# Kernel tuning notes

Hardware: AMD Instinct MI355X
Metric: run time of the kernel (lower is better)

Reference implementation:

```python
import math
import jax
import jax.numpy as jnp
from jax import lax

D_MODEL = 1024
BATCH = 8
SEQ = 2048
DEPTH = 2

CTX_LEN = 256
GRID_W = 64
EPS = 1e-6
N_MOD = 6

SSD_HEADS = 16
SSD_HEAD_DIM = 64
SSD_WIDTH = SSD_HEADS * SSD_HEAD_DIM
SSD_GROUPS = 4
SSD_STATE = 128
SSD_CONV = 3
SSD_CHUNK = 128
SSD_BC_WIDTH = SSD_GROUPS * SSD_STATE
SSD_CONV_CH = SSD_WIDTH + 2 * SSD_BC_WIDTH
SSD_DT_MIN = 1e-3
SSD_DT_MAX = 1e-1

ATT_HEADS = 8
ATT_HEAD_DIM = 64
ATT_V_DIM = 2 * ATT_HEAD_DIM
ATT_QK_WIDTH = ATT_HEADS * 2 * ATT_HEAD_DIM
ATT_WIDTH = ATT_HEADS * ATT_V_DIM
ATT_SCALE = ATT_HEAD_DIM ** -0.5
Q_BLOCK = 128
ROPE_BASE = 10000.0
ROPE_PAIRS = ATT_HEAD_DIM // 4

N_BRANCH = 2
D_FF = 2816
FFN_CONV = 3

IN_SIZES = (SSD_WIDTH, SSD_CONV_CH, 2 * SSD_HEADS, ATT_QK_WIDTH, ATT_QK_WIDTH, ATT_WIDTH, N_BRANCH * D_MODEL)
IN_WIDTH = SSD_WIDTH + SSD_CONV_CH + 2 * SSD_HEADS + 2 * ATT_QK_WIDTH + ATT_WIDTH + N_BRANCH * D_MODEL


def rmsnorm(x, w):
    xf = x.astype(jnp.float32)
    y = xf * lax.rsqrt(jnp.mean(xf * xf, axis=-1, keepdims=True) + EPS)
    return (y * w.astype(jnp.float32)).astype(x.dtype)


def modulate(h, shift, scale):
    return h * (1.0 + scale) + shift


def dwconv_centred(x, w, b):
    k_w = w.shape[0]
    pad = k_w // 2
    n = x.shape[1]
    xp = jnp.pad(x, ((0, 0), (pad, pad), (0, 0)))
    y = xp[:, 0:n] * w[0]
    for k in range(1, k_w):
        y = y + xp[:, k:k + n] * w[k]
    return y + b


def split_in(u):
    points = []
    acc = 0
    for s in IN_SIZES[:-1]:
        acc += s
        points.append(acc)
    return jnp.split(u, points, axis=-1)


def segsum(a):
    t = a.shape[-1]
    cs = jnp.cumsum(a, axis=-1)
    diff = cs[..., :, None] - cs[..., None, :]
    mask = jnp.tril(jnp.ones((t, t), dtype=bool))
    return jnp.where(mask, diff, -jnp.inf)


def ssd_scan(xs, dt, a_head, b_mat, c_mat, h0):
    bsz, n, n_heads, p = xs.shape
    g, s_dim = b_mat.shape[-2:]
    r = n_heads // g
    nc = n // SSD_CHUNK
    xd = (xs * dt[..., None]).reshape(bsz, nc, SSD_CHUNK, g, r, p)
    a = (dt * a_head).reshape(bsz, nc, SSD_CHUNK, g, r).transpose(0, 3, 4, 1, 2)
    a_cs = jnp.cumsum(a, axis=-1)
    bc = b_mat.reshape(bsz, nc, SSD_CHUNK, g, s_dim)
    cc = c_mat.reshape(bsz, nc, SSD_CHUNK, g, s_dim)
    cb = jnp.einsum('bclgn,bcsgn->bgcls', cc, bc)
    decay_in = jnp.exp(segsum(a))
    y_diag = jnp.einsum('bgcls,bgrcls,bcsgrp->bclgrp', cb, decay_in, xd)
    decay_to_end = jnp.exp(a_cs[..., -1:] - a_cs)
    states = jnp.einsum('bclgn,bgrcl,bclgrp->bcgrpn', bc, decay_to_end, xd)
    states = jnp.concatenate([h0.reshape(bsz, 1, g, r, p, s_dim).astype(states.dtype), states], axis=1)
    chunk_tot = jnp.pad(a_cs[..., -1], ((0, 0), (0, 0), (0, 0), (1, 0)))
    decay_chunk = jnp.exp(segsum(chunk_tot))
    states = jnp.einsum('bgrzc,bcgrpn->bzgrpn', decay_chunk, states)
    h_in, h_last = states[:, :-1], states[:, -1]
    y_off = jnp.einsum('bclgn,bcgrpn,bgrcl->bclgrp', cc, h_in, jnp.exp(a_cs))
    y = (y_diag + y_off).reshape(bsz, n, n_heads, p)
    return y, h_last.reshape(bsz, n_heads, p, s_dim)


def ssd_branch(xbc_l, dt_raw_l, z_l, xbc_c, dt_raw_c, z_c, conv_w, conv_b, a_log, dt_bias, d_skip, norm_w, with_ctx):
    a_dir = -jnp.exp(a_log.astype(jnp.float32))
    dt_b = dt_bias.astype(jnp.float32)

    def prep(xbc, dt_raw):
        bsz, n, _ = xbc.shape
        xbc = jax.nn.silu(dwconv_centred(xbc, conv_w, conv_b))
        xs, b_mat, c_mat = jnp.split(xbc, [SSD_WIDTH, SSD_WIDTH + SSD_BC_WIDTH], axis=-1)
        xs = xs.reshape(bsz, n, SSD_HEADS, SSD_HEAD_DIM)
        b_mat = b_mat.reshape(bsz, n, SSD_GROUPS, SSD_STATE)
        c_mat = c_mat.reshape(bsz, n, SSD_GROUPS, SSD_STATE)
        dt = jax.nn.softplus(dt_raw.astype(jnp.float32).reshape(bsz, n, 2, SSD_HEADS) + dt_b)
        return xs, b_mat, c_mat, dt

    def flip(t):
        return jnp.flip(t, axis=1)

    xs_c, b_c, c_c, dt_c = prep(xbc_c, dt_raw_c)
    xs_l, b_l, c_l, dt_l = prep(xbc_l, dt_raw_l)
    bsz = xs_l.shape[0]
    h0 = jnp.zeros((bsz, SSD_HEADS, SSD_HEAD_DIM, SSD_STATE), jnp.float32)
    yf_c, hf_c = ssd_scan(xs_c, dt_c[:, :, 0], a_dir[0], b_c, c_c, h0)
    yb_c, hb_c = ssd_scan(flip(xs_c), flip(dt_c[:, :, 1]), a_dir[1], flip(b_c), flip(c_c), h0)
    yf_l, _ = ssd_scan(xs_l, dt_l[:, :, 0], a_dir[0], b_l, c_l, hf_c)
    yb_l, _ = ssd_scan(flip(xs_l), flip(dt_l[:, :, 1]), a_dir[1], flip(b_l), flip(c_l), hb_c)

    def readout(xs, yf, yb_rev, z):
        bsz_, n, _, _ = xs.shape
        y = yf + flip(yb_rev) + d_skip.astype(jnp.float32)[:, None] * xs
        y = y.reshape(bsz_, n, SSD_WIDTH).astype(z.dtype) * jax.nn.silu(z)
        return rmsnorm(y, norm_w)

    y_l = readout(xs_l, yf_l, yb_l, z_l)
    y_c = readout(xs_c, yf_c, yb_c, z_c) if with_ctx else None
    return y_l, y_c


def rope_2d_tables(n_tokens):
    rows = n_tokens // GRID_W
    inv_freq = ROPE_BASE ** (-jnp.arange(ROPE_PAIRS, dtype=jnp.float32) / ROPE_PAIRS)
    row_pos = jnp.arange(rows, dtype=jnp.float32)
    col_pos = jnp.arange(GRID_W, dtype=jnp.float32)
    ang_r = jnp.broadcast_to(row_pos[:, None, None] * inv_freq, (rows, GRID_W, ROPE_PAIRS))
    ang_c = jnp.broadcast_to(col_pos[None, :, None] * inv_freq, (rows, GRID_W, ROPE_PAIRS))
    ang = jnp.stack([ang_r, ang_c], axis=2).reshape(n_tokens, 2, ROPE_PAIRS)
    return jnp.cos(ang), jnp.sin(ang)


def apply_rope_2d(x, cos, sin):
    xs = x.astype(jnp.float32).reshape(*x.shape[:-1], 2, 2, ROPE_PAIRS)
    x1, x2 = xs[..., 0, :], xs[..., 1, :]
    c = cos[None, :, None, None]
    s = sin[None, :, None, None]
    out = jnp.stack([x1 * c - x2 * s, x2 * c + x1 * s], axis=-2)
    return out.reshape(x.shape).astype(x.dtype)


def diff_softmax_attend(q, k, v, lam):
    s = jnp.einsum('bqhcd,bkhcd->bhcqk', q, k).astype(jnp.float32) * ATT_SCALE
    p = jax.nn.softmax(s, axis=-1)
    p_diff = p[:, :, 0] - lam * p[:, :, 1]
    return jnp.einsum('bhqk,bkhe->bqhe', p_diff.astype(v.dtype), v)


def diff_attn_branch(q_l, k_l, v_l, q_c, k_c, v_c, cos, sin, lambdas, subln_w, layer_idx, with_ctx):
    bsz, n, _ = q_l.shape
    n_ctx = q_c.shape[1]
    lam_init = 0.8 - 0.6 * math.exp(-0.3 * layer_idx)
    lf = lambdas.astype(jnp.float32)
    lam = jnp.exp(jnp.sum(lf[0] * lf[1])) - jnp.exp(jnp.sum(lf[2] * lf[3])) + lam_init
    qk_shape = (ATT_HEADS, 2, ATT_HEAD_DIM)
    q_l = apply_rope_2d(q_l.reshape(bsz, n, *qk_shape), cos, sin)
    k_l = apply_rope_2d(k_l.reshape(bsz, n, *qk_shape), cos, sin)
    v_l = v_l.reshape(bsz, n, ATT_HEADS, ATT_V_DIM)
    q_c = q_c.reshape(bsz, n_ctx, *qk_shape)
    k_c = k_c.reshape(bsz, n_ctx, *qk_shape)
    v_c = v_c.reshape(bsz, n_ctx, ATT_HEADS, ATT_V_DIM)
    k_all = jnp.concatenate([k_c, k_l], axis=1)
    v_all = jnp.concatenate([v_c, v_l], axis=1)
    nb = n // Q_BLOCK
    q_blocks = q_l.reshape(bsz, nb, Q_BLOCK, *qk_shape).swapaxes(0, 1)
    o_l = lax.map(lambda qb: diff_softmax_attend(qb, k_all, v_all, lam), q_blocks)
    o_l = o_l.swapaxes(0, 1).reshape(bsz, n, ATT_HEADS, ATT_V_DIM)

    def readout(o):
        return (rmsnorm(o, subln_w) * (1.0 - lam_init)).reshape(o.shape[0], o.shape[1], ATT_WIDTH)

    y_l = readout(o_l)
    y_c = readout(diff_softmax_attend(q_c, k_c, v_c, lam)) if with_ctx else None
    return y_l, y_c


def branch_merge(y_s, y_a, gates, w_br_s, w_br_a, w_o):
    g_s, g_a = jnp.split(jax.nn.sigmoid(gates), N_BRANCH, axis=-1)
    return (g_s * (y_s @ w_br_s) + g_a * (y_a @ w_br_a)) @ w_o


def conv_ffn(h, w_u, conv_w, conv_b, w_d):
    u = dwconv_centred(h @ w_u, conv_w, conv_b)
    a, v = jnp.split(u, 2, axis=-1)
    return (jax.nn.silu(a) * v) @ w_d


def setup_inputs(seed: int = 0) -> dict:
    key = jax.random.key(seed)
    ks = jax.random.split(key, 26)
    f32 = jnp.float32

    def nrm(k, shape, scale):
        return jax.random.normal(k, shape, f32) * scale

    x = nrm(ks[0], (BATCH, SEQ, D_MODEL), 1.0)
    c = nrm(ks[1], (BATCH, D_MODEL), 1.0)
    ctx = nrm(ks[2], (BATCH, CTX_LEN, D_MODEL), 1.0)
    c_ctx = nrm(ks[3], (D_MODEL,), 1.0)
    w_mod = nrm(ks[4], (DEPTH, D_MODEL, N_MOD * D_MODEL), 0.5 * D_MODEL ** -0.5)
    b_mod = nrm(ks[5], (DEPTH, N_MOD * D_MODEL), 0.02)
    norm1_w = 1.0 + nrm(ks[6], (DEPTH, D_MODEL), 0.02)
    w_in = nrm(ks[7], (DEPTH, D_MODEL, IN_WIDTH), D_MODEL ** -0.5)
    ssd_conv_w = nrm(ks[8], (DEPTH, SSD_CONV, SSD_CONV_CH), SSD_CONV ** -0.5)
    ssd_conv_b = nrm(ks[9], (DEPTH, SSD_CONV_CH), 0.02)
    ssd_a_log = jnp.log(jax.random.uniform(ks[10], (DEPTH, 2, SSD_HEADS), f32, 1.0, 16.0))
    u_dt = jax.random.uniform(ks[11], (DEPTH, 2, SSD_HEADS), f32)
    dt0 = jnp.exp(u_dt * (math.log(SSD_DT_MAX) - math.log(SSD_DT_MIN)) + math.log(SSD_DT_MIN))
    ssd_dt_bias = dt0 + jnp.log(-jnp.expm1(-dt0))
# ... rest of the reference not shown
```

## Files before the change

kernel.hip:

```cpp
#include <hip/hip_runtime.h>
#include <hip/hip_cooperative_groups.h>
#include <cstdio>
#include <cstdint>
namespace cg = cooperative_groups;

#define DI __device__ __forceinline__
typedef unsigned short bf16_t;
typedef short bf16x8 __attribute__((ext_vector_type(8)));
typedef float f32x4 __attribute__((ext_vector_type(4)));
typedef unsigned u32x4 __attribute__((ext_vector_type(4)));
typedef unsigned u32x2 __attribute__((ext_vector_type(2)));

constexpr int D = 1024, SEQ = 2048, CTXL = 256, DFF = 2816, DFF2 = 5632;
constexpr int NIN = 8224, NINP = 8448, USTR = 6144;
constexpr int LDS_HALF = 73728;
constexpr int LDS_BYTES = 2 * LDS_HALF + 32;
#define VHALF __builtin_amdgcn_readfirstlane((int)(threadIdx.x >> 8))
#define VB (VHALF * (int)gridDim.x + (int)blockIdx.x)
#define VG ((int)gridDim.x * 2)
constexpr float EPSN = 1e-6f;
constexpr int CONV_TILES = 9872;

struct Params {
  const float *x, *c, *ctx, *c_ctx, *w_mod, *b_mod, *norm1_w, *w_in, *ssd_conv_w, *ssd_conv_b, *a_log, *dt_bias,
      *ssd_d, *ssd_norm_w, *diff_lambda, *subln_w, *w_br_ssd, *w_br_att, *w_out, *norm2_w, *w_up, *ffn_conv_w,
      *ffn_conv_b, *w_down, *final_norm_w;
  float* out;
  bf16_t *wt_in, *wt_brs, *wt_bra, *wt_o, *wt_up, *wt_down;
  bf16_t *U, *KK, *VT, *H, *YS, *YA, *MG, *H2;
  float *DT, *ST, *DEC, *SSQ, *XC, *MODP, *MOD, *ROPE, *LAM, *CSB;
  unsigned* BAR;
  int nbg, pad;
};

typedef __bf16 bf16v2_t __attribute__((ext_vector_type(2)));
typedef float f32v2_t __attribute__((ext_vector_type(2)));
DI unsigned pack2(float a, float b) { f32v2_t v = {a, b}; bf16v2_t r = __builtin_convertvector(v, bf16v2_t); return __builtin_bit_cast(unsigned, r); }
DI bf16_t f2bf(float x) { return (bf16_t)(pack2(x, 0.f) & 0xffffu); }
DI float bf2f(bf16_t h) { return __uint_as_float(((unsigned)h) << 16); }
DI float lo_f(unsigned u) { return __uint_as_float(u << 16); }
DI float hi_f(unsigned u) { return __uint_as_float(u & 0xffff0000u); }
DI void unpack8(u32x4 v, float (&f)[8]) {
  f[0] = lo_f(v.x); f[1] = hi_f(v.x); f[2] = lo_f(v.y); f[3] = hi_f(v.y);
  f[4] = lo_f(v.z); f[5] = hi_f(v.z); f[6] = lo_f(v.w); f[7] = hi_f(v.w);
}
DI float silu_f(float x) { return x * __builtin_amdgcn_rcpf(1.f + __expf(-x)); }
DI float sigm_f(float x) { return __builtin_amdgcn_rcpf(1.f + __expf(-x)); }
DI float softplus_f(float x) { return x > 20.f ? x : log1pf(expf(x)); }
DI float shfl_idx(float v, int src_lane) { return __builtin_bit_cast(float, __builtin_amdgcn_ds_bpermute(src_lane << 2, __builtin_bit_cast(int, v))); }
#define LAS3 __attribute__((address_space(3)))
DI void half_sync(unsigned char* vlds, int tid) {
  __builtin_amdgcn_fence(__ATOMIC_RELEASE, "workgroup");
  if ((tid & 63) == 0) {
    LAS3 unsigned* cnt = (LAS3 unsigned*)((LAS3 unsigned char*)vlds + (VHALF ? (LDS_HALF + 20) : (2 * LDS_HALF + 16)));
    const unsigned old = __hip_atomic_fetch_add(cnt, 1u, __ATOMIC_RELAXED, __HIP_MEMORY_SCOPE_WORKGROUP);
    const unsigned target = (old & ~3u) + 4u;
    while ((int)(__hip_atomic_load(cnt, __ATOMIC_RELAXED, __HIP_MEMORY_SCOPE_WORKGROUP) - target) < 0) __builtin_amdgcn_s_sleep(0);
  }
  __builtin_amdgcn_fence(__ATOMIC_ACQUIRE, "workgroup");
}
#define HSYNC() half_sync(lds, tid)
#define MFMA16(a, b, c) __builtin_amdgcn_mfma_f32_16x16x32_bf16((a), (b), (c), 0, 0, 0)

DI const float* xin_row(const Params& p, int layer, int g, int r) {
  const int nl = p.nbg * SEQ;
  if (r < nl) return (layer == 0 ? p.x : p.out) + ((size_t)g * nl + r) * D;
  return (layer == 0 ? p.ctx : p.XC) + ((size_t)g * p.nbg * CTXL + (r - nl)) * D;
}
DI float* xout_row(const Params& p, int g, int r) {
  const int nl = p.nbg * SEQ;
  if (r < nl) return p.out + ((size_t)g * nl + r) * D;
  return p.XC + ((size_t)g * p.nbg * CTXL + (r - nl)) * D;
}
DI int mod_row(const Params& p, int g, int r) {
  const int nl = p.nbg * SEQ;
  return r < nl ? g * p.nbg + r / SEQ : 8;
}

DI int xcd_lin(int round) {
  const int chunk = gridDim.x >> 3;
  return (round * 8 + (blockIdx.x & 7)) * chunk + (blockIdx.x >> 3);
}
DI void tile_map(int t, int MT, int NT, int& mt, int& nt) {
  const int fb = NT >> 3, rem = NT & 7, full = fb * 8 * MT;
  if (t < full) { const int band = t / (8 * MT), r = t - band * 8 * MT; mt = r >> 3; nt = band * 8 + (r & 7); }
  else { const int r = t - full; mt = r / rem; nt = fb * 8 + r % rem; }
}

template <int NI>
DI void gemm_mainloop(const bf16_t* __restrict__ A, int lda, const bf16_t* __restrict__ B, int ldb, int K,
                      f32x4 (&acc)[NI][4], unsigned char* lds, int tid) {
  bf16_t* sA = (bf16_t*)lds;
  bf16_t* sB = (bf16_t*)(lds + 32768);
  const int lane = tid & 63, w = tid >> 6, wm = w & 1, wn = w >> 1, l15 = lane & 15, quad = lane >> 4;
  u32x4 ra0[4], rb0[NI], ra1[4], rb1[NI];
  const int nk = K >> 6;
  const int srow = tid >> 3, skc = (tid & 7) * 8;
  const bf16_t* Ap = A + (size_t)srow * lda + skc;
  const bf16_t* Bp = B + (size_t)srow * ldb + skc;
  const int soff = srow * 64 + (((tid & 7) ^ (srow & 7)) * 8);
  const int sw7 = l15 & 7;
#define G_LOAD(RA, RB, KT)                                                              \
  _Pragma("unroll") for (int r = 0; r < 4; ++r) {                                       \
    RA[r] = *(const u32x4*)(Ap + (size_t)(32 * r) * lda + (KT) * 64);                   \
    if (r < NI) RB[r] = *(const u32x4*)(Bp + (size_t)(32 * r) * ldb + (KT) * 64);       \
  }
#define G_STORE(RA, RB, BUF)                                                            \
  _Pragma("unroll") for (int r = 0; r < 4; ++r) {                                       \
    *(u32x4*)(sA + (BUF) * 8192 + soff + 32 * r * 64) = RA[r];                          \
    if (r < NI) *(u32x4*)(sB + (BUF) * 8192 + soff + 32 * r * 64) = RB[r];              \
  }
#define G_COMPUTE(BUF)                                                                  \
// ... 62 lines not shown
    for (int i = VB * 256 + tid; i < 2 * 28672; i += VG * 256) {
      const int layer = i / 28672, e = i % 28672;
      *(u32x4*)(p.wt_in + (size_t)layer * NINP * D + (size_t)NIN * D + (size_t)e * 8) = z;
    }
  }
  float* sc = (float*)lds;
  for (int item = VB; item < 384; item += VG) {
    const int l = item / 192, rem = item % 192, nc = rem >> 3, kc = rem & 7;
    for (int idx = tid; idx < 1152; idx += 256) {
      const int r = idx >> 7, k = idx & 127;
      const float cv = r < 8 ? p.c[r * D + kc * 128 + k] : p.c_ctx[kc * 128 + k];
      sc[idx] = cv / (1.f + expf(-cv));
    }
    HSYNC();
    float a0 = 0, a1 = 0, a2 = 0, a3 = 0, a4 = 0, a5 = 0, a6 = 0, a7 = 0, a8 = 0;
    const int n = nc * 256 + tid;
    const float* wp = p.w_mod + ((size_t)l * D + kc * 128) * 6144 + n;
#pragma unroll 8
    for (int k = 0; k < 128; ++k) {
      const float wv = wp[(size_t)k * 6144];
      a0 += sc[k] * wv; a1 += sc[128 + k] * wv; a2 += sc[256 + k] * wv; a3 += sc[384 + k] * wv; a4 += sc[512 + k] * wv;
      a5 += sc[640 + k] * wv; a6 += sc[768 + k] * wv; a7 += sc[896 + k] * wv; a8 += sc[1024 + k] * wv;
    }
    float* op = p.MODP + ((size_t)(kc * 2 + l) * 9) * 6144 + n;
    op[0] = a0; op[6144] = a1; op[2 * 6144] = a2; op[3 * 6144] = a3; op[4 * 6144] = a4;
    op[5 * 6144] = a5; op[6 * 6144] = a6; op[7 * 6144] = a7; op[8 * 6144] = a8;
    HSYNC();
  }
  float* tile = (float*)lds;
  for (int item = VB; item < 2 * CONV_TILES; item += VG) {
    const int layer = item / CONV_TILES;
    int t = item % CONV_TILES;
    const float* src; bf16_t* dst; const float* scale = nullptr; int ld, sc0, dr0, ncols, K;
    if (t < 4112) {
      src = p.w_in + (size_t)layer * D * NIN; dst = p.wt_in + (size_t)layer * NINP * D; ld = NIN; K = D;
      if (t < 1536) { sc0 = 0; dr0 = 0; ncols = 3072; }
      else if (t < 3072) { t -= 1536; sc0 = 3104; dr0 = 3072; ncols = 3072; }
      else if (t < 4096) { t -= 3072; sc0 = 6176; dr0 = 6144; ncols = 2048; }
      else { t -= 4096; sc0 = 3072; dr0 = 8192; ncols = 32; }
    } else if (t < 4112 + 1536) {
      t -= 4112; const int which = t >> 9; t &= 511;
      ld = D; K = D; sc0 = 0; dr0 = 0; ncols = D;
      if (which == 0) { src = p.w_br_ssd + (size_t)layer * D * D; dst = p.wt_brs + (size_t)layer * D * D; scale = p.ssd_norm_w + layer * D; }
      else if (which == 1) { src = p.w_br_att + (size_t)layer * D * D; dst = p.wt_bra + (size_t)layer * D * D; }
      else { src = p.w_out + (size_t)layer * D * D; dst = p.wt_o + (size_t)layer * D * D; }
    } else if (t < 4112 + 1536 + 2816) {
      t -= 4112 + 1536;
      src = p.w_up + (size_t)layer * D * DFF2; dst = p.wt_up + (size_t)layer * DFF2 * D; ld = DFF2; K = D; sc0 = 0; dr0 = 0; ncols = DFF2;
    } else {
      t -= 4112 + 1536 + 2816;
      src = p.w_down + (size_t)layer * DFF * D; dst = p.wt_down + (size_t)layer * D * DFF; ld = D; K = DFF; sc0 = 0; dr0 = 0; ncols = D;
    }
    const int nct = ncols >> 5;
    const int tn = t % nct, tk = t / nct;
    const int k0 = tk * 64, n0 = tn * 32;
#pragma unroll
    for (int i = 0; i < 2; ++i) {
      const int kk = (tid >> 3) + 32 * i, n4 = (tid & 7) * 4;
      f32x4 v = *(const f32x4*)(src + (size_t)(k0 + kk) * ld + sc0 + n0 + n4);
      if (scale) { const float sv = scale[k0 + kk]; v[0] *= sv; v[1] *= sv; v[2] *= sv; v[3] *= sv; }
      tile[kk * 33 + n4] = v[0]; tile[kk * 33 + n4 + 1] = v[1]; tile[kk * 33 + n4 + 2] = v[2]; tile[kk * 33 + n4 + 3] = v[3];
    }
    HSYNC();
    {
      const int nn = tid >> 3, k8 = (tid & 7) * 8;
      const float* tp = tile + k8 * 33 + nn;
      u32x4 pk = {pack2(tp[0], tp[33]), pack2(tp[66], tp[99]), pack2(tp[132], tp[165]), pack2(tp[198], tp[231])};
      *(u32x4*)(dst + (size_t)(dr0 + n0 + nn) * K + k0 + k8) = pk;
    }
    HSYNC();
  }
}

DI void phase0b(const Params& p, int tid) {
  for (int i = VB * 256 + tid; i < 2 * 9 * 6144; i += VG * 256) {
    const int n = i % 6144, lr = i / 6144, l = lr / 9, r = lr % 9;
    float s = p.b_mod[l * 6144 + n];
#pragma unroll
    for (int kc = 0; kc < 8; ++kc) s += p.MODP[((size_t)(kc * 2 + l) * 9 + r) * 6144 + n];
    p.MOD[i] = s;
  }
}

DI void norm_phase(const Params& p, int layer, int g, int which, int nrows, bf16_t* Hdst, int sub_idx, int sub_cnt, int tid) {
  const int lane = tid & 63, w = __builtin_amdgcn_readfirstlane(tid >> 6);
  const float* nw = (which == 0 ? p.norm1_w : p.norm2_w) + layer * D;
  bf16_t* __restrict__ Hout = Hdst;
  int r = sub_idx * 4 + w;
  f32x4 v[4];
  if (r < nrows) {
    const float* src = which == 0 ? xin_row(p, layer, g, r) : xout_row(p, g, r);
#pragma unroll
    for (int i = 0; i < 4; ++i) v[i] = *(const f32x4*)(src + lane * 4 + 256 * i);
  }
  while (r < nrows) {
    const int rn = r + sub_cnt * 4;
    f32x4 vn[4];
    if (rn < nrows) {
      const float* srcn = which == 0 ? xin_row(p, layer, g, rn) : xout_row(p, g, rn);
#pragma unroll
      for (int i = 0; i < 4; ++i) vn[i] = *(const f32x4*)(srcn + lane * 4 + 256 * i);
    }
    const float* mod = p.MOD + (size_t)(layer * 9 + mod_row(p, g, r)) * 6144 + (which ? 3072 : 0);
    f32x4 wv[4], sh[4], scv[4];
#pragma unroll
    for (int i = 0; i < 4; ++i) {
      const int col = lane * 4 + 256 * i;
      wv[i] = *(const f32x4*)(nw + col); sh[i] = *(const f32x4*)(mod + col); scv[i] = *(const f32x4*)(mod + 1024 + col);
    }
    float ss = 0.f;
#pragma unroll
    for (int i = 0; i < 4; ++i) ss += v[i][0] * v[i][0] + v[i][1] * v[i][1] + v[i][2] * v[i][2] + v[i][3] * v[i][3];
#pragma unroll
    for (int o = 32; o > 0; o >>= 1) ss += shfl_idx(ss, lane ^ o);
    const float rstd = rsqrtf(ss * (1.f / D) + EPSN);
#pragma unroll
    for (int i = 0; i < 4; ++i) {
      const int col = lane * 4 + 256 * i;
      float o0 = v[i][0] * rstd * wv[i][0] * (1.f + scv[i][0]) + sh[i][0];
      float o1 = v[i][1] * rstd * wv[i][1] * (1.f + scv[i][1]) + sh[i][1];
      float o2 = v[i][2] * rstd * wv[i][2] * (1.f + scv[i][2]) + sh[i][2];
      float o3 = v[i][3] * rstd * wv[i][3] * (1.f + scv[i][3]) + sh[i][3];
      u32x2 pk = {pack2(o0, o1), pack2(o2, o3)};
      *(u32x2*)(Hout + (size_t)r * D + col) = pk;
    }
#pragma unroll
    for (int i = 0; i < 4; ++i) v[i] = vn[i];
    r = rn;
  }
}


DI void conv_silu8(const bf16_t* __restrict__ Up, bool hp, bool hn, const float* __restrict__ cw, const float* __restrict__ cb,
                   int ci, float (&o)[8]) {
  const u32x4 z4 = {0u, 0u, 0u, 0u};
  const u32x4 cur = *(const u32x4*)Up;
  const u32x4 prv = hp ? *(const u32x4*)(Up - USTR) : z4;
  const u32x4 nxt = hn ? *(const u32x4*)(Up + USTR) : z4;
  float c[8], pv[8], nx[8];
  unpack8(cur, c); unpack8(prv, pv); unpack8(nxt, nx);
  const f32x4 w0a = *(const f32x4*)(cw + ci), w0b = *(const f32x4*)(cw + ci + 4);
  const f32x4 w1a = *(const f32x4*)(cw + 2048 + ci), w1b = *(const f32x4*)(cw + 2048 + ci + 4);
  const f32x4 w2a = *(const f32x4*)(cw + 4096 + ci), w2b = *(const f32x4*)(cw + 4096 + ci + 4);
  const f32x4 ba = *(const f32x4*)(cb + ci), bb = *(const f32x4*)(cb + ci + 4);
#pragma unroll
  for (int e = 0; e < 4; ++e) {
    const float xa = w0a[e] * pv[e] + w1a[e] * c[e] + w2a[e] * nx[e] + ba[e];
    const float xb = w0b[e] * pv[4 + e] + w1b[e] * c[4 + e] + w2b[e] * nx[4 + e] + bb[e];
    o[e] = silu_f(xa); o[4 + e] = silu_f(xb);
  }
}

DI int chunk_row0(const Params& p, int lb, int cid) {
  return cid < 2 ? p.nbg * SEQ + lb * CTXL + cid * 128 : lb * SEQ + (cid - 2) * 128;
}

DI void ssd_scan_prep(const Params& p, int layer, int row0, int h, float* fl, unsigned char* lds, int tid) {
  float* dtf = fl; float* dtb = fl + 128; float* csf = fl + 256; float* rsb = fl + 384;
  if (tid < 128) {
    const float rf = p.DT[(size_t)(row0 + tid) * 32 + h] + p.dt_bias[layer * 32 + h];
    const float rb = p.DT[(size_t)(row0 + tid) * 32 + 16 + h] + p.dt_bias[layer * 32 + 16 + h];
    dtf[tid] = softplus_f(rf); dtb[tid] = softplus_f(rb);
  }
  HSYNC();
  if (tid < 64) {
    const float Af = -expf(p.a_log[layer * 32 + h]), Ab = -expf(p.a_log[layer * 32 + 16 + h]);
    const float v0 = dtf[2 * tid] * Af, v1 = dtf[2 * tid + 1] * Af;
    const float s = v0 + v1;
    float inc = s;
#pragma unroll
    for (int o = 1; o < 64; o <<= 1) { const float t = shfl_idx(inc, tid >= o ? tid - o : tid); if (tid >= o) inc += t; }
    const float ex = inc - s;
    csf[2 * tid] = ex + v0; csf[2 * tid + 1] = ex + v0 + v1;
    const float w0 = dtb[2 * tid] * Ab, w1 = dtb[2 * tid + 1] * Ab;
    const float s2 = w0 + w1;
    float inc2 = s2;
#pragma unroll
    for (int o = 1; o < 64; o <<= 1) { const float t = shfl_idx(inc2, tid + o < 64 ? tid + o : tid); if (tid + o < 64) inc2 += t; }
    const float ex2 = inc2 - s2;
// ... 718 lines not shown
#define LDB(dst, b, h) _Pragma("unroll") for (int n = 0; n < 2; ++n) _Pragma("unroll") for (int k = 0; k < 2; ++k) \
    dst[n][k] = *reinterpret_cast<const bf16x8*>((char*)SB(b, h) + g8_lds_byte(wc * 32 + n * 16 + fr, k * 32 + fq * 8))
#define MMA(ai, bj, At_, Bt_) do { __builtin_amdgcn_s_setprio(1); \
    _Pragma("unroll") for (int m = 0; m < 4; ++m) _Pragma("unroll") for (int n = 0; n < 2; ++n) _Pragma("unroll") for (int k = 0; k < 2; ++k) \
      acc[ai][bj][m][n] = __builtin_amdgcn_mfma_f32_16x16x32_bf16(At_[m][k], Bt_[n][k], acc[ai][bj][m][n], 0, 0, 0); \
    __builtin_amdgcn_s_setprio(0); } while (0)
#define WAIT_V(n) asm volatile("s_waitcnt vmcnt(" #n ")" ::: "memory")
#define WAIT_L(n) asm volatile("s_waitcnt lgkmcnt(" #n ")" ::: "memory")
#define BAR __builtin_amdgcn_s_barrier()
#define SCHED __builtin_amdgcn_sched_barrier(0)
  bf16x8 At[4][2], B0[2][2], B1[2][2];
  constexpr int nt = GK / GBK;
  STAGE(SB(0, 0), Xp, 0, 0); STAGE(SA(0, 0), Wp, 0, 0);
  STAGE(SB(0, 1), Xp, GHALF, 0); STAGE(SA(0, 1), Wp, GHALF, 0);
  if (wr == 1) BAR;
  WAIT_V(4); BAR;
  STAGE(SB(1, 0), Xp, 0, 1); STAGE(SA(1, 0), Wp, 0, 1); STAGE(SB(1, 1), Xp, GHALF, 1);
  WAIT_V(6); BAR;
  for (int t = 0; t < nt - 2; t += 2) {
    LDB(B0, 0, 0); SCHED; LDA(At, 0, 0); STAGE(SA(1, 1), Wp, GHALF, t + 1);
    WAIT_L(8); BAR; WAIT_L(0); MMA(0, 0, At, B0); BAR; SCHED;
    LDB(B1, 0, 1); STAGE(SB(0, 0), Xp, 0, t + 2);
    BAR; WAIT_L(0); MMA(0, 1, At, B1); BAR;
    LDA(At, 0, 1); STAGE(SA(0, 0), Wp, 0, t + 2);
    BAR; WAIT_L(0); MMA(1, 0, At, B0); BAR; SCHED;
    STAGE(SB(0, 1), Xp, GHALF, t + 2);
    WAIT_V(6); BAR; MMA(1, 1, At, B1); BAR;
    LDB(B0, 1, 0); SCHED; LDA(At, 1, 0); STAGE(SA(0, 1), Wp, GHALF, t + 2);
    WAIT_L(8); BAR; WAIT_L(0); MMA(0, 0, At, B0); BAR; SCHED;
    LDB(B1, 1, 1); STAGE(SB(1, 0), Xp, 0, t + 3);
    BAR; WAIT_L(0); MMA(0, 1, At, B1); BAR;
    LDA(At, 1, 1); STAGE(SA(1, 0), Wp, 0, t + 3);
    BAR; WAIT_L(0); MMA(1, 0, At, B0); BAR; SCHED;
    STAGE(SB(1, 1), Xp, GHALF, t + 3);
    WAIT_V(6); BAR; MMA(1, 1, At, B1); BAR;
  }
  { LDB(B0, 0, 0); LDA(At, 0, 0); STAGE(SA(1, 1), Wp, GHALF, nt - 1);
    BAR; WAIT_L(0); MMA(0, 0, At, B0); BAR;
    LDB(B1, 0, 1); BAR; WAIT_L(0); MMA(0, 1, At, B1); BAR;
    LDA(At, 0, 1); WAIT_V(4); BAR; WAIT_L(0); MMA(1, 0, At, B0); MMA(1, 1, At, B1); BAR; }
  { LDB(B0, 1, 0); LDA(At, 1, 0); WAIT_V(2); BAR; WAIT_L(0); MMA(0, 0, At, B0); BAR;
    LDB(B1, 1, 1); WAIT_V(0); BAR; WAIT_L(0); MMA(0, 1, At, B1); BAR;
    LDA(At, 1, 1); BAR; WAIT_L(0); MMA(1, 0, At, B0); MMA(1, 1, At, B1); BAR; }
  if (wr == 0) BAR;
#undef SA
#undef SB
#undef STAGE
#undef LDA
#undef LDB
#undef MMA
#undef WAIT_V
#undef WAIT_L
#undef BAR
#undef SCHED
}
DI void zero_acc8p(f32x4 (&acc)[2][2][4][2]) {
#pragma unroll
  for (int a = 0; a < 2; ++a)
#pragma unroll
    for (int b = 0; b < 2; ++b)
#pragma unroll
      for (int m = 0; m < 4; ++m) { acc[a][b][m][0] = (f32x4){0.f, 0.f, 0.f, 0.f}; acc[a][b][m][1] = (f32x4){0.f, 0.f, 0.f, 0.f}; }
}

DI int inproj_main_tiles(int MT, int NT) {
  const int total = MT * NT, whole = (total / (int)gridDim.x) * (int)gridDim.x;
  return (whole > 0 && whole / MT >= 25 && total - whole <= (int)gridDim.x) ? whole : total;
}
DI void inproj_tile(const Params& p, int layer, int g, int item, unsigned char* lds, int tid_) {
  const int nl = p.nbg * SEQ, mg = p.nbg * (SEQ + CTXL);
  const int MT = mg >> 8;
  const bf16_t* Wt = p.wt_in + (size_t)layer * NINP * D;
  {
    int tid = tid_;
    asm volatile("" : "+v"(tid));
    const int wid = tid >> 6, lane = tid & 63, wr = wid >> 2, wc = wid & 3, fr = lane & 15, fq = lane >> 4;
    const int mt = item % MT, kpos = item / MT;
    const int nt = kpos == 0 ? 32 : (kpos <= 28 ? kpos + 3 : kpos - 29);
    const int m0 = mt * 256, n0 = nt * 256;
    asm volatile("s_waitcnt vmcnt(0)" ::: "memory");
    __syncthreads();
    f32x4 acc[2][2][4][2];
    zero_acc8p(acc);
    gemm8p(Wt + (size_t)n0 * D, (layer == 0 ? p.H2 : p.H) + (size_t)m0 * D, acc, lds, tid);
    const bool lat = m0 < nl;
#pragma unroll
    for (int ai = 0; ai < 2; ++ai) {
      const int c0 = n0 + ai * 128 + wr * 64;
      if (c0 >= 3072 && c0 < 5120 && lat) {
#pragma unroll
        for (int bj = 0; bj < 2; ++bj)
#pragma unroll
          for (int ni = 0; ni < 2; ++ni) {
            const int r = m0 + bj * 128 + wc * 32 + ni * 16 + fr, t = r & (SEQ - 1), pr = t >> 6, pc = t & 63;
#pragma unroll
            for (int j = 0; j < 4; ++j) {
              const int f = fq * 4 + j;
              const float cr = p.ROPE[(pr * 16 + f) * 2], sr = p.ROPE[(pr * 16 + f) * 2 + 1];
              const float cc = p.ROPE[(pc * 16 + f) * 2], sc = p.ROPE[(pc * 16 + f) * 2 + 1];
              float x1 = acc[ai][bj][0][ni][j], x2 = acc[ai][bj][1][ni][j];
              acc[ai][bj][0][ni][j] = x1 * cr - x2 * sr; acc[ai][bj][1][ni][j] = x2 * cr + x1 * sr;
              x1 = acc[ai][bj][2][ni][j]; x2 = acc[ai][bj][3][ni][j];
              acc[ai][bj][2][ni][j] = x1 * cc - x2 * sc; acc[ai][bj][3][ni][j] = x2 * cc + x1 * sc;
            }
            asm volatile("" ::: "memory");
          }
      }
    }
    if (n0 < 5120 || (n0 >= 6144 && n0 < 8192)) {
      bf16_t* stg = (bf16_t*)lds + wid * (64 * 136);
#pragma unroll
      for (int ai = 0; ai < 2; ++ai)
#pragma unroll
        for (int bj = 0; bj < 2; ++bj)
#pragma unroll
          for (int ni = 0; ni < 2; ++ni)
#pragma unroll
            for (int mi = 0; mi < 4; ++mi) {
              const f32x4 v = acc[ai][bj][mi][ni];
              u32x2 pk = {pack2(v[0], v[1]), pack2(v[2], v[3])};
              *(u32x2*)(stg + (bj * 32 + ni * 16 + fr) * 136 + ai * 64 + mi * 16 + fq * 4) = pk;
            }
      __syncthreads();
#pragma unroll
      for (int ai = 0; ai < 2; ++ai) {
        const int c0 = n0 + ai * 128 + wr * 64;
#pragma unroll
        for (int k = 0; k < 8; ++k) {
          const int c = lane + 64 * k, rl = c >> 3, cc = c & 7;
          const u32x4 v = *(const u32x4*)(stg + rl * 136 + ai * 64 + cc * 8);
          const int r = m0 + (rl >> 5) * 128 + wc * 32 + (rl & 31);
          bf16_t* dst;
          if (n0 >= 4096 && n0 < 5120) {
            int lb, kj;
            if (lat) { lb = r >> 11; kj = CTXL + (r & (SEQ - 1)); } else { const int rc = r - nl; lb = rc >> 8; kj = rc & 255; }
            const int hh = (c0 - 4096) >> 7, cd0 = (c0 - 4096) & 127;
            dst = p.KK + ((size_t)(lb * 8 + hh) * 2304 + kj) * 128 + cd0;
          } else {
            dst = p.U + (size_t)r * USTR + (n0 < 4096 ? c0 : c0 - 2048);
          }
          *(u32x4*)(dst + cc * 8) = v;
        }
      }
    } else if (n0 < 6144) {
      bf16_t* stg = (bf16_t*)lds + wid * (128 * 72);
#pragma unroll
      for (int ai = 0; ai < 2; ++ai)
#pragma unroll
        for (int bj = 0; bj < 2; ++bj)
#pragma unroll
          for (int ni = 0; ni < 2; ++ni)
#pragma unroll
            for (int mi = 0; mi < 4; ++mi)
#pragma unroll
              for (int j = 0; j < 4; ++j)
                stg[(ai * 64 + mi * 16 + fq * 4 + j) * 72 + bj * 32 + ni * 16 + fr] = f2bf(acc[ai][bj][mi][ni][j]);
      __syncthreads();
#pragma unroll
      for (int k = 0; k < 16; ++k) {
        const int c = lane + 64 * k, el = c >> 3, cc = c & 7;
        const u32x4 v = *(const u32x4*)(stg + el * 72 + cc * 8);
        const int r = m0 + (cc >> 2) * 128 + wc * 32 + (cc & 3) * 8;
        int lb, kj;
        if (lat) { lb = r >> 11; kj = CTXL + (r & (SEQ - 1)); } else { const int rc = r - nl; lb = rc >> 8; kj = rc & 255; }
        const int n = n0 + (el >> 6) * 128 + wr * 64 + (el & 63);
        const int hh = (n - 5120) >> 7, e = (n - 5120) & 127;
        *(u32x4*)(p.VT + ((size_t)(lb * 8 + hh) * 128 + e) * 2304 + kj) = v;
      }
    } else if (n0 == 8192 && wr == 0) {
#pragma unroll
      for (int bj = 0; bj < 2; ++bj)
#pragma unroll
        for (int ni = 0; ni < 2; ++ni) {
          const int r = m0 + bj * 128 + wc * 32 + ni * 16 + fr;
#pragma unroll
          for (int mi = 0; mi < 2; ++mi) *(f32x4*)(p.DT + (size_t)r * 32 + mi * 16 + fq * 4) = acc[0][bj][mi][ni];
        }
    }
  }
}
DI void inproj_phase(const Params& p, int layer, int g, unsigned char* lds, int tid_) {
  const int MT = (p.nbg * (SEQ + CTXL)) >> 8, NT = NINP >> 8;
  const int n_main = inproj_main_tiles(MT, NT);
  for (int item = blockIdx.x; item < n_main; item += gridDim.x) inproj_tile(p, layer, g, item, lds, tid_);
}

DI void up_phase(const Params& p, int layer, int mrows, unsigned char* lds, int tid_) {
  const int MT = mrows >> 8, NT = DFF2 >> 8;
  const bf16_t* Wt = p.wt_up + (size_t)layer * DFF2 * D;
  bf16_t* UF = p.U;
  for (int item = blockIdx.x; item < MT * NT; item += gridDim.x) {
    int tid = tid_;
    asm volatile("" : "+v"(tid));
    const int wid = tid >> 6, lane = tid & 63, wr = wid >> 2, wc = wid & 3, fr = lane & 15, fq = lane >> 4;
    const int mt = item % MT, nt = item / MT;
    const int m0 = mt * 256, n0 = nt * 256;
    asm volatile("s_waitcnt vmcnt(0)" ::: "memory");
    __syncthreads();
    f32x4 acc[2][2][4][2];
    zero_acc8p(acc);
    gemm8p(Wt + (size_t)n0 * D, p.H + (size_t)m0 * D, acc, lds, tid);
    bf16_t* stg = (bf16_t*)lds + wid * (64 * 136);
#pragma unroll
    for (int ai = 0; ai < 2; ++ai)
#pragma unroll
      for (int bj = 0; bj < 2; ++bj)
#pragma unroll
        for (int ni = 0; ni < 2; ++ni)
#pragma unroll
          for (int mi = 0; mi < 4; ++mi) {
            const f32x4 v = acc[ai][bj][mi][ni];
            u32x2 pk = {pack2(v[0], v[1]), pack2(v[2], v[3])};
            *(u32x2*)(stg + (bj * 32 + ni * 16 + fr) * 136 + ai * 64 + mi * 16 + fq * 4) = pk;
          }
    __syncthreads();
#pragma unroll
    for (int ai = 0; ai < 2; ++ai) {
      const int c0 = n0 + ai * 128 + wr * 64;
#pragma unroll
      for (int k = 0; k < 8; ++k) {
        const int c = lane + 64 * k, rl = c >> 3, cc = c & 7;
        const u32x4 v = *(const u32x4*)(stg + rl * 136 + ai * 64 + cc * 8);
        const int r = m0 + (rl >> 5) * 128 + wc * 32 + (rl & 31);
        *(u32x4*)(UF + (size_t)r * DFF2 + c0 + cc * 8) = v;
      }
    }
  }
}

DI void act_phase(const Params& p, int layer, int mrows, int tid) {
  const bf16_t* __restrict__ UF = p.U;
  bf16_t* __restrict__ HID = (bf16_t*)p.ST;
  const int nl = p.nbg * SEQ;
  const float* __restrict__ cw = p.ffn_conv_w + (size_t)layer * 3 * DFF2;
  const float* cb = p.ffn_conv_b + (size_t)layer * DFF2;
  const int total = mrows * (DFF / 8);
  const u32x4 z4 = {0u, 0u, 0u, 0u};
#pragma unroll 4
  for (int idx = VB * 256 + tid; idx < total; idx += VG * 256) {
    const int r = idx / (DFF / 8), j0 = (idx % (DFF / 8)) * 8;
    int t, sl;
    if (r < nl) { t = r & (SEQ - 1); sl = SEQ; } else { t = (r - nl) & (CTXL - 1); sl = CTXL; }
    const bool hp = t > 0, hn = t < sl - 1;
    const bf16_t* up = UF + (size_t)r * DFF2 + j0;
    float res[8];
    float av[8], vv[8];
#pragma unroll
    for (int half = 0; half < 2; ++half) {
      const bf16_t* q = up + half * DFF;
      const int ci = half * DFF + j0;
      float c[8], pv[8], nx[8];
      unpack8(*(const u32x4*)q, c);
      unpack8(hp ? *(const u32x4*)(q - DFF2) : z4, pv);
      unpack8(hn ? *(const u32x4*)(q + DFF2) : z4, nx);
#pragma unroll
      for (int e = 0; e < 8; ++e) {
        const float xx = cw[ci + e] * pv[e] + cw[DFF2 + ci + e] * c[e] + cw[2 * DFF2 + ci + e] * nx[e] + cb[ci + e];
        if (half == 0) av[e] = xx; else vv[e] = xx;
      }
    }
#pragma unroll
    for (int e = 0; e < 8; ++e) res[e] = silu_f(av[e]) * vv[e];
    u32x4 pk = {pack2(res[0], res[1]), pack2(res[2], res[3]), pack2(res[4], res[5]), pack2(res[6], res[7])};
    *(u32x4*)(HID + (size_t)r * DFF + j0) = pk;
  }
}

DI void final_phase(const Params& p, int tid) {
  const int lane = tid & 63, w = __builtin_amdgcn_readfirstlane(tid >> 6);
  f32x4 wv[4];
#pragma unroll
  for (int i = 0; i < 4; ++i) wv[i] = *(const f32x4*)(p.final_norm_w + lane * 4 + 256 * i);
  int r = VB * 4 + w;
  f32x4 v[4];
  if (r < 8 * SEQ) {
#pragma unroll
    for (int i = 0; i < 4; ++i) v[i] = *(const f32x4*)(p.out + (size_t)r * D + lane * 4 + 256 * i);
  }
  while (r < 8 * SEQ) {
    const int rn = r + VG * 4;
    f32x4 vn[4];
    if (rn < 8 * SEQ) {
#pragma unroll
      for (int i = 0; i < 4; ++i) vn[i] = *(const f32x4*)(p.out + (size_t)rn * D + lane * 4 + 256 * i);
    }
    float ss = 0.f;
#pragma unroll
    for (int i = 0; i < 4; ++i) ss += v[i][0] * v[i][0] + v[i][1] * v[i][1] + v[i][2] * v[i][2] + v[i][3] * v[i][3];
#pragma unroll
    for (int o = 32; o > 0; o >>= 1) ss += shfl_idx(ss, lane ^ o);
    const float rstd = rsqrtf(ss * (1.f / D) + EPSN);
    float* dst = p.out + (size_t)r * D;
#pragma unroll
    for (int i = 0; i < 4; ++i) {
      f32x4 o;
      o[0] = v[i][0] * rstd * wv[i][0]; o[1] = v[i][1] * rstd * wv[i][1]; o[2] = v[i][2] * rstd * wv[i][2]; o[3] = v[i][3] * rstd * wv[i][3];
      *(f32x4*)(dst + lane * 4 + 256 * i) = o;
    }
#pragma unroll
    for (int i = 0; i < 4; ++i) v[i] = vn[i];
    r = rn;
  }
}


#define XB_TMO      128
#define XB_XCNT(j)  (256  + 64 * (j))
#define XB_XSUB(j)  (1280 + 64 * (j))
#define XB_XGEN(j)  (2304 + 64 * (j))
#define XB_TOP      3328
#define XB_TOPGEN   3392
#define XCD_BAR_WORDS 3456
#define XB_SPIN_CAP (1u << 22)
#define LAS __attribute__((address_space(3)))
DI unsigned xb_ld(unsigned* p) { return __hip_atomic_load(p, __ATOMIC_RELAXED, __HIP_MEMORY_SCOPE_AGENT); }
DI unsigned xb_add(unsigned* p, unsigned v) { return __hip_atomic_fetch_add(p, v, __ATOMIC_RELAXED, __HIP_MEMORY_SCOPE_AGENT); }
DI unsigned xb_xcc_id() { return (unsigned)__builtin_amdgcn_s_getreg((3 << 11) | 20) & 0xFu; }
#define XB_SPIN(cond, bar) do { unsigned _sp = 0; while (cond) { __builtin_amdgcn_s_sleep(1); \
    if ((++_sp & 255u) == 0u) { if (xb_ld(&(bar)[XB_TMO])) break; if (_sp > XB_SPIN_CAP) { atomicAdd(&(bar)[XB_TMO], 1u); break; } } } } while (0)
struct XcdBarrier { unsigned* bar; unsigned x; volatile LAS unsigned* st; };
DI XcdBarrier xcd_barrier_post(unsigned* bar, volatile LAS unsigned* st) {
  XcdBarrier b; b.bar = bar; b.x = xb_xcc_id(); b.st = st;
  if (threadIdx.x == 0) (void)xb_add(&bar[XB_XCNT(b.x)], 1u);
  return b;
}
DI void xcd_barrier_complete(unsigned* bar, unsigned x, unsigned& nloc, unsigned& nx) {
  const unsigned G = gridDim.x * gridDim.y * gridDim.z;
  unsigned sum, cnt, sp = 0u;
  for (;;) {
    sum = 0u; cnt = 0u;
#pragma unroll 1
    for (unsigned j = 0; j < 16; ++j) { const unsigned c = xb_ld(&bar[XB_XCNT(j)]); sum += c; cnt += (c > 0u) ? 1u : 0u; }
    if (sum == G) break;
    __builtin_amdgcn_s_sleep(1);
    if ((++sp & 255u) == 0u) { if (xb_ld(&bar[XB_TMO])) break; if (sp > XB_SPIN_CAP) { atomicAdd(&bar[XB_TMO], 1u); break; } }
  }
  const unsigned mine = xb_ld(&bar[XB_XCNT(x)]);
  nloc = mine > 0u ? mine : 1u; nx = cnt > 0u ? cnt : 1u;
}
template <bool FIRST>
DI void xcd_barrier_t(const XcdBarrier& b) {
  asm volatile("s_waitcnt vmcnt(0)" ::: "memory");
  __syncthreads();
  if (threadIdx.x == 0) {
    unsigned* bar = b.bar;
    __builtin_amdgcn_s_waitcnt(0);
    unsigned nloc = b.st[0], nx = b.st[1];
    if (FIRST) { xcd_barrier_complete(bar, b.x, nloc, nx); b.st[0] = nloc; b.st[1] = nx; }
    const unsigned old = xb_add(&bar[XB_XSUB(b.x)], 1u);
    const unsigned gen = old / nloc;
    if (old + 1u == (gen + 1u) * nloc) {
      __builtin_amdgcn_fence(__ATOMIC_RELEASE, "agent");
      asm volatile("s_waitcnt vmcnt(0)" ::: "memory");
      const unsigned og = xb_add(&bar[XB_TOP], 1u);
      const unsigned tg = og / nx;
      if (og + 1u == (tg + 1u) * nx) xb_add(&bar[XB_TOPGEN], 1u);
      else XB_SPIN(xb_ld(&bar[XB_TOPGEN]) == tg, bar);
      __builtin_amdgcn_fence(__ATOMIC_ACQUIRE, "agent");
      xb_add(&bar[XB_XGEN(b.x)], 1u);
      asm volatile("s_waitcnt vmcnt(0)" ::: "memory");
    } else {
      XB_SPIN(xb_ld(&bar[XB_XGEN(b.x)]) == gen, bar);
      __builtin_amdgcn_fence(__ATOMIC_ACQUIRE, "agent");
      asm volatile("s_waitcnt vmcnt(0)" ::: "memory");
    }
  }
  __syncthreads();
}
DI void xcd_barrier(const XcdBarrier& b) { xcd_barrier_t<false>(b); }

__global__ void __launch_bounds__(512) mega_fwd(Params p) {
  extern __shared__ __attribute__((aligned(16))) unsigned char lds[];
  cg::grid_group grid = cg::this_grid();
  const int tid0 = threadIdx.x;
#define OPQ() ({ int t_ = tid0; asm volatile("" : "+v"(t_)); t_; })
#define OPQV() (OPQ() & 255)
  unsigned char* vlds = lds + VHALF * LDS_HALF;
  volatile LAS unsigned* xst = (volatile LAS unsigned*)(lds + 2 * LDS_HALF);
  if (tid0 == 0) { xst[0] = 0u; xst[1] = 0u; xst[2] = 0u; xst[3] = 0u; xst[4] = 0u; xst[5] = 0u; xst[6] = 0u; xst[7] = 0u; }
  __syncthreads();
  const XcdBarrier xb = xcd_barrier_post(p.BAR, xst);
  phase0(p, vlds, OPQV());
  if (p.pad == 0x7fffffff) grid.sync();
  xcd_barrier_t<true>(xb);
  phase0b(p, OPQV());
  xcd_barrier(xb);
  const int ngroups = 8 / p.nbg;
  const int nl = p.nbg * SEQ, mg = p.nbg * (SEQ + CTXL);
  for (int g = 0; g < ngroups; ++g) {
    for (int layer = 0; layer < 2; ++layer) {
      const int mrows = layer == 0 ? mg : nl;
      if (layer != 0 || g == 0) {
        norm_phase(p, layer, g, 0, mg, layer == 0 ? p.H2 : p.H, VB, VG, OPQV());
        xcd_barrier(xb);
      }
      inproj_phase(p, layer, g, lds, OPQ());
      xcd_barrier(xb);
      mix_phase(p, layer, g, lds, OPQ());
      xcd_barrier(xb);
      recur_phase(p, OPQV());
      xcd_barrier(xb);
      ssdout_phase(p, layer, g, vlds, OPQV());
      xcd_barrier(xb);
      merge_phase(p, layer, g, mrows, vlds, OPQV());
      xcd_barrier(xb);
      resid_gemm_phase(p, layer, g, mrows, p.MG, D, p.wt_o + (size_t)layer * D * D, 2048, true, vlds, OPQV());
      xcd_barrier(xb);
      norm_phase(p, layer, g, 1, mrows, p.H, VB, VG, OPQV());
      xcd_barrier(xb);
      up_phase(p, layer, mrows, lds, OPQ());
      if (layer == 1 && g + 1 < ngroups) {
        const int ntile = (mrows >> 8) * (DFF2 >> 8);
        const int nbusy = ntile > (int)gridDim.x ? ntile - (int)gridDim.x : 0;
        if ((int)blockIdx.x >= nbusy && nbusy < (int)gridDim.x)
          norm_phase(p, 0, g + 1, 0, mg, p.H2, ((int)blockIdx.x - nbusy) * 2 + VHALF, 2 * ((int)gridDim.x - nbusy), OPQV());
      }
      xcd_barrier(xb);
      act_phase(p, layer, mrows, OPQV());
      xcd_barrier(xb);
      resid_gemm_phase(p, layer, g, mrows, (const bf16_t*)p.ST, DFF, p.wt_down + (size_t)layer * D * DFF, 5120, false, vlds, OPQV());
      xcd_barrier(xb);
    }
  }
  final_phase(p, OPQV());
}

static size_t ws_need(int nbg, size_t* offs) {
  size_t o = 0;
  auto take = [&](size_t bytes) { size_t r = o; o += (bytes + 255) & ~(size_t)255; return r; };
  offs[0] = take((size_t)2 * NINP * D * 2);
  offs[1] = take((size_t)2 * D * D * 2);
  offs[2] = take((size_t)2 * D * D * 2);
  offs[3] = take((size_t)2 * D * D * 2);
  offs[4] = take((size_t)2 * DFF2 * D * 2);
  offs[5] = take((size_t)2 * D * DFF * 2);
  const size_t mg = (size_t)nbg * 2304;
  offs[6] = take(mg * USTR * 2);
  offs[7] = take((size_t)nbg * 8 * 2304 * 128 * 2);
  offs[8] = take((size_t)nbg * 8 * 128 * 2304 * 2);
  offs[9] = take(mg * D * 2);
  offs[10] = take(mg * D * 2);
  offs[11] = take(mg * D * 2);
  offs[12] = take(mg * D * 2);
  offs[13] = take(mg * 32 * 4);
  offs[14] = take((size_t)nbg * 2 * 16 * 18 * 8192 * 4);
  offs[15] = take((size_t)nbg * 2 * 16 * 18 * 4);
  offs[16] = take(mg * 16 * 4);
  offs[17] = take((size_t)8 * CTXL * D * 4);
  offs[18] = take((size_t)8 * 2 * 9 * 6144 * 4);
  offs[19] = take((size_t)2 * 9 * 6144 * 4);
  offs[20] = take((size_t)1024 * 2 * 4);
  offs[21] = take(256);
  offs[22] = take(XCD_BAR_WORDS * 4);
  offs[23] = take((size_t)nbg * 18 * 16 * 512 * 4);
  offs[24] = take(mg * D * 2);
  return o;
}

extern "C" void kernel_launch(void* const* d_in, const int* in_sizes, int n_in, void* d_out, int out_size, void* d_ws,
                              size_t ws_size, hipStream_t stream) {
  static int grid_blocks = 0;
  if (grid_blocks == 0) {
    int dev = 0, cus = 0, per_cu = 0;
    hipGetDevice(&dev);
    hipDeviceGetAttribute(&cus, hipDeviceAttributeMultiprocessorCount, dev);
    hipFuncSetAttribute((const void*)mega_fwd, hipFuncAttributeMaxDynamicSharedMemorySize, LDS_BYTES);
    hipOccupancyMaxActiveBlocksPerMultiprocessor(&per_cu, (const void*)mega_fwd, 512, LDS_BYTES);
    if (per_cu < 1) { fprintf(stderr, "occupancy query returned %d\n", per_cu); per_cu = 1; }
    if (per_cu > 1) per_cu = 1;
    grid_blocks = cus * per_cu;
  }
  size_t offs[32];
  int nbg = 8;
  while (nbg > 1 && ws_need(nbg, offs) > ws_size) nbg >>= 1;
  const size_t need = ws_need(nbg, offs);
  if (need > ws_size) { fprintf(stderr, "workspace too small: need %zu have %zu\n", need, ws_size); return; }
  Params p{};
  const float** ins = (const float**)&p.x;
  for (int i = 0; i < 25; ++i) ins[i] = (const float*)d_in[i];
  p.out = (float*)d_out;
  unsigned char* ws = (unsigned char*)d_ws;
  p.wt_in = (bf16_t*)(ws + offs[0]); p.wt_brs = (bf16_t*)(ws + offs[1]); p.wt_bra = (bf16_t*)(ws + offs[2]);
  p.wt_o = (bf16_t*)(ws + offs[3]); p.wt_up = (bf16_t*)(ws + offs[4]); p.wt_down = (bf16_t*)(ws + offs[5]);
  p.U = (bf16_t*)(ws + offs[6]); p.KK = (bf16_t*)(ws + offs[7]); p.VT = (bf16_t*)(ws + offs[8]);
  p.H = (bf16_t*)(ws + offs[9]); p.YS = (bf16_t*)(ws + offs[10]); p.YA = (bf16_t*)(ws + offs[11]); p.MG = (bf16_t*)(ws + offs[12]);
  p.DT = (float*)(ws + offs[13]); p.ST = (float*)(ws + offs[14]); p.DEC = (float*)(ws + offs[15]); p.SSQ = (float*)(ws + offs[16]);
  p.XC = (float*)(ws + offs[17]); p.MODP = (float*)(ws + offs[18]); p.MOD = (float*)(ws + offs[19]);
  p.ROPE = (float*)(ws + offs[20]); p.LAM = (float*)(ws + offs[21]);
  p.BAR = (unsigned*)(ws + offs[22]);
  p.CSB = (float*)(ws + offs[23]);
  p.H2 = (bf16_t*)(ws + offs[24]);
  p.nbg = nbg; p.pad = 0;
  hipMemsetAsync(p.BAR, 0, XCD_BAR_WORDS * 4, stream);
  void* args[] = {&p};
  hipError_t e = hipLaunchCooperativeKernel((const void*)mega_fwd, dim3(grid_blocks), dim3(512), args, LDS_BYTES, stream);
  if (e != hipSuccess) fprintf(stderr, "cooperative launch failed: %s (grid %d)\n", hipGetErrorString(e), grid_blocks);
}
```

Before: 4.578 ms.

## Drop cross-group norm overlap buffer and hoist conv weights in act phase

Removes the H2 double buffer and the trick that ran the next group's layer-0 input norm on idle blocks during the up-projection phase. Layer-0 norm now runs as its own phase with a barrier every group. Separately, act_phase gives each thread a fixed column chunk so the depthwise conv weights and bias load into registers once, not per row. This frees workspace and simplifies scheduling, at the cost of an extra grid barrier and norm phase per group.

Result: no change. 4.504 ms (-1.6%).

```diff
diff --git a/kernel.hip b/kernel.hip
--- a/kernel.hip
+++ b/kernel.hip
@@ -27,7 +27,7 @@
       *ffn_conv_b, *w_down, *final_norm_w;
   float* out;
   bf16_t *wt_in, *wt_brs, *wt_bra, *wt_o, *wt_up, *wt_down;
-  bf16_t *U, *KK, *VT, *H, *YS, *YA, *MG, *H2;
+  bf16_t *U, *KK, *VT, *H, *YS, *YA, *MG;
   float *DT, *ST, *DEC, *SSQ, *XC, *MODP, *MOD, *ROPE, *LAM, *CSB;
   unsigned* BAR;
   int nbg, pad;
@@ -256,11 +256,11 @@
   }
 }
 
-DI void norm_phase(const Params& p, int layer, int g, int which, int nrows, bf16_t* Hdst, int sub_idx, int sub_cnt, int tid) {
+DI void norm_phase(const Params& p, int layer, int g, int which, int nrows, int tid) {
   const int lane = tid & 63, w = __builtin_amdgcn_readfirstlane(tid >> 6);
   const float* nw = (which == 0 ? p.norm1_w : p.norm2_w) + layer * D;
-  bf16_t* __restrict__ Hout = Hdst;
-  int r = sub_idx * 4 + w;
+  bf16_t* __restrict__ Hout = p.H;
+  int r = VB * 4 + w;
   f32x4 v[4];
   if (r < nrows) {
     const float* src = which == 0 ? xin_row(p, layer, g, r) : xout_row(p, g, r);
@@ -268,7 +268,7 @@
     for (int i = 0; i < 4; ++i) v[i] = *(const f32x4*)(src + lane * 4 + 256 * i);
   }
   while (r < nrows) {
-    const int rn = r + sub_cnt * 4;
+    const int rn = r + VG * 4;
     f32x4 vn[4];
     if (rn < nrows) {
       const float* srcn = which == 0 ? xin_row(p, layer, g, rn) : xout_row(p, g, rn);
@@ -1153,7 +1153,7 @@
     __syncthreads();
     f32x4 acc[2][2][4][2];
     zero_acc8p(acc);
-    gemm8p(Wt + (size_t)n0 * D, (layer == 0 ? p.H2 : p.H) + (size_t)m0 * D, acc, lds, tid);
+    gemm8p(Wt + (size_t)n0 * D, p.H + (size_t)m0 * D, acc, lds, tid);
     const bool lat = m0 < nl;
 #pragma unroll
     for (int ai = 0; ai < 2; ++ai) {
@@ -1304,29 +1304,38 @@
   bf16_t* __restrict__ HID = (bf16_t*)p.ST;
   const int nl = p.nbg * SEQ;
   const float* __restrict__ cw = p.ffn_conv_w + (size_t)layer * 3 * DFF2;
-  const float* cb = p.ffn_conv_b + (size_t)layer * DFF2;
-  const int total = mrows * (DFF / 8);
+  const float* __restrict__ cb = p.ffn_conv_b + (size_t)layer * DFF2;
   const u32x4 z4 = {0u, 0u, 0u, 0u};
-#pragma unroll 4
-  for (int idx = VB * 256 + tid; idx < total; idx += VG * 256) {
-    const int r = idx / (DFF / 8), j0 = (idx % (DFF / 8)) * 8;
+  constexpr int NCH = DFF / 8;
+  const int gid = VB * 256 + tid;
+  const int slots = (VG * 256) / NCH;
+  const int jc = gid % NCH, rslot = gid / NCH;
+  if (rslot >= slots) return;
+  const int j0 = jc * 8;
+  float w0[2][8], w1[2][8], w2[2][8], bb[2][8];
+#pragma unroll
+  for (int half = 0; half < 2; ++half) {
+    const int ci = half * DFF + j0;
+#pragma unroll
+    for (int e = 0; e < 8; ++e) { w0[half][e] = cw[ci + e]; w1[half][e] = cw[DFF2 + ci + e]; w2[half][e] = cw[2 * DFF2 + ci + e]; bb[half][e] = cb[ci + e]; }
+  }
+#pragma unroll 2
+  for (int r = rslot; r < mrows; r += slots) {
     int t, sl;
     if (r < nl) { t = r & (SEQ - 1); sl = SEQ; } else { t = (r - nl) & (CTXL - 1); sl = CTXL; }
     const bool hp = t > 0, hn = t < sl - 1;
     const bf16_t* up = UF + (size_t)r * DFF2 + j0;
-    float res[8];
-    float av[8], vv[8];
+    float av[8], vv[8], res[8];
 #pragma unroll
     for (int half = 0; half < 2; ++half) {
       const bf16_t* q = up + half * DFF;
-      const int ci = half * DFF + j0;
       float c[8], pv[8], nx[8];
       unpack8(*(const u32x4*)q, c);
       unpack8(hp ? *(const u32x4*)(q - DFF2) : z4, pv);
       unpack8(hn ? *(const u32x4*)(q + DFF2) : z4, nx);
 #pragma unroll
       for (int e = 0; e < 8; ++e) {
-        const float xx = cw[ci + e] * pv[e] + cw[DFF2 + ci + e] * c[e] + cw[2 * DFF2 + ci + e] * nx[e] + cb[ci + e];
+        const float xx = w0[half][e] * pv[e] + w1[half][e] * c[e] + w2[half][e] * nx[e] + bb[half][e];
         if (half == 0) av[e] = xx; else vv[e] = xx;
       }
     }
@@ -1461,10 +1470,8 @@
   for (int g = 0; g < ngroups; ++g) {
     for (int layer = 0; layer < 2; ++layer) {
       const int mrows = layer == 0 ? mg : nl;
-      if (layer != 0 || g == 0) {
-        norm_phase(p, layer, g, 0, mg, layer == 0 ? p.H2 : p.H, VB, VG, OPQV());
-        xcd_barrier(xb);
-      }
+      norm_phase(p, layer, g, 0, mg, OPQV());
+      xcd_barrier(xb);
       inproj_phase(p, layer, g, lds, OPQ());
       xcd_barrier(xb);
       mix_phase(p, layer, g, lds, OPQ());
@@ -1477,15 +1484,9 @@
       xcd_barrier(xb);
       resid_gemm_phase(p, layer, g, mrows, p.MG, D, p.wt_o + (size_t)layer * D * D, 2048, true, vlds, OPQV());
       xcd_barrier(xb);
-      norm_phase(p, layer, g, 1, mrows, p.H, VB, VG, OPQV());
+      norm_phase(p, layer, g, 1, mrows, OPQV());
       xcd_barrier(xb);
       up_phase(p, layer, mrows, lds, OPQ());
-      if (layer == 1 && g + 1 < ngroups) {
-        const int ntile = (mrows >> 8) * (DFF2 >> 8);
-        const int nbusy = ntile > (int)gridDim.x ? ntile - (int)gridDim.x : 0;
-        if ((int)blockIdx.x >= nbusy && nbusy < (int)gridDim.x)
-          norm_phase(p, 0, g + 1, 0, mg, p.H2, ((int)blockIdx.x - nbusy) * 2 + VHALF, 2 * ((int)gridDim.x - nbusy), OPQV());
-      }
       xcd_barrier(xb);
       act_phase(p, layer, mrows, OPQV());
       xcd_barrier(xb);
@@ -1524,7 +1525,6 @@
   offs[21] = take(256);
   offs[22] = take(XCD_BAR_WORDS * 4);
   offs[23] = take((size_t)nbg * 18 * 16 * 512 * 4);
-  offs[24] = take(mg * D * 2);
   return o;
 }
 
@@ -1541,7 +1541,7 @@
     if (per_cu > 1) per_cu = 1;
     grid_blocks = cus * per_cu;
   }
-  size_t offs[32];
+  size_t offs[24];
   int nbg = 8;
   while (nbg > 1 && ws_need(nbg, offs) > ws_size) nbg >>= 1;
   const size_t need = ws_need(nbg, offs);
@@ -1560,7 +1560,6 @@
   p.ROPE = (float*)(ws + offs[20]); p.LAM = (float*)(ws + offs[21]);
   p.BAR = (unsigned*)(ws + offs[22]);
   p.CSB = (float*)(ws + offs[23]);
-  p.H2 = (bf16_t*)(ws + offs[24]);
   p.nbg = nbg; p.pad = 0;
   hipMemsetAsync(p.BAR, 0, XCD_BAR_WORDS * 4, stream);
   void* args[] = {&p};
```
